# Kernel optimization log

Measured on AMD Instinct MI355X. Metric: run time of the kernel, lower is better.

## Reference

```python
import jax
import jax.numpy as jnp
from jax import lax
import numpy as np

D_MODEL = 1024
BATCH = 16
SEQ = 256
DEPTH = 4
DEC_BATCH = 4
DEC_SEQ = 2048
PAST_LEN = 256

GRID_W = 64
N_MIXERS = 3
N_POOL = len(range(0, DEPTH, N_MIXERS))
N_MLA = len(range(1, DEPTH, N_MIXERS))
N_NA = len(range(2, DEPTH, N_MIXERS))

POOL_WINDOWS = (2, 4, 8, 16)
POOL_GROUPS = len(POOL_WINDOWS)
POOL_GROUP_DIM = D_MODEL // POOL_GROUPS

MLA_HEADS = 8
QK_NOPE = 128
QK_ROPE = 64
V_HEAD = 128
Q_LORA = D_MODEL // 2
KV_LORA = D_MODEL // 4
MLA_WIDTH = MLA_HEADS * V_HEAD
MLA_SCALE = (QK_NOPE + QK_ROPE) ** -0.5

NA_HEADS = 16
NA_HEAD_DIM = 64
NA_WIDTH = NA_HEADS * NA_HEAD_DIM
NA_WIN_R = 8
NA_WIN_C = 16
NA_Q_COLS = 16
NA_K_COLS = 2 * NA_WIN_C
NA_SCALE = NA_HEAD_DIM ** -0.5

Q_BLOCK = 128
ROPE_BASE = 10000.0
LN_EPS = 1e-5
RMS_EPS = 1e-6
NEG_INF = -1e30
DEEPNORM_ALPHA = (2 * DEPTH) ** 0.25
DEEPNORM_BETA = (8 * DEPTH) ** -0.25


def layer_norm(x, g, b):
    xf = x.astype(jnp.float32)
    mu = jnp.mean(xf, -1, keepdims=True)
    var = jnp.mean(jnp.square(xf - mu), -1, keepdims=True)
    return ((xf - mu) * lax.rsqrt(var + LN_EPS) * g + b).astype(x.dtype)


def rms_norm(x, g):
    xf = x.astype(jnp.float32)
    return (xf * lax.rsqrt(jnp.mean(xf * xf, -1, keepdims=True) + RMS_EPS) * g).astype(x.dtype)


def adaln(cond, w, b):
    m = jax.nn.silu(cond) @ w + b
    return jnp.split(m[:, None, :], 3, axis=-1)


def axial_rope(x):
    L, dr = x.shape[1], x.shape[-1]
    nf = dr // 4
    inv = ROPE_BASE ** (-jnp.arange(nf, dtype=jnp.float32) / nf)
    t = jnp.arange(L)
    pos = jnp.stack([t // GRID_W, t % GRID_W], -1).astype(jnp.float32)
    ang = pos[:, :, None] * inv
    shape = (1, L) + (1,) * (x.ndim - 3) + (2, nf)
    cos = jnp.cos(ang).reshape(shape)
    sin = jnp.sin(ang).reshape(shape)
    xs = x.astype(jnp.float32).reshape(x.shape[:-1] + (2, 2 * nf))
    x1, x2 = jnp.split(xs, 2, axis=-1)
    out = jnp.concatenate([x1 * cos - x2 * sin, x1 * sin + x2 * cos], -1)
    return out.reshape(x.shape).astype(x.dtype)


def blocked_attention(q, k, v, scale):
    B, Lq, H, dk = q.shape
    nb = Lq // Q_BLOCK
    qb = q.reshape(B, nb, Q_BLOCK, H, dk).transpose(1, 0, 2, 3, 4)

    def one_block(qblk):
        s = jnp.einsum('bqhd,bkhd->bhqk', qblk, k).astype(jnp.float32) * scale
        p = jax.nn.softmax(s, axis=-1)
        return jnp.einsum('bhqk,bkhd->bqhd', p.astype(v.dtype), v)

    o = lax.map(one_block, qb)
    return o.transpose(1, 0, 2, 3, 4).reshape(B, Lq, H, v.shape[-1])


def pool_branch(h, w_in, w_grp, scale, w_out):
    u, z = jnp.split(h @ w_in, 2, axis=-1)
    B, L, _ = u.shape
    ug = u.reshape(B, L, POOL_GROUPS, POOL_GROUP_DIM).astype(jnp.float32)
    csum = jnp.concatenate([jnp.zeros_like(ug[:, :1]), jnp.cumsum(ug, axis=1)], axis=1)
    t = jnp.arange(L)[:, None]
    w = jnp.array(POOL_WINDOWS)[None, :]
    lo = jnp.clip(t - w // 2, 0, L)
    hi = jnp.clip(t + w - w // 2, 0, L)
    gi = jnp.arange(POOL_GROUPS)[None, :]
    win_sum = csum[:, hi, gi] - csum[:, lo, gi]
    cnt = (hi - lo).astype(jnp.float32)[None, :, :, None]
    mixed = (win_sum / cnt - ug).astype(h.dtype)
    mixed = jnp.einsum('blgc,gcd->blgd', mixed, w_grp).reshape(B, L, D_MODEL) * scale
    return (mixed * jax.nn.silu(z)) @ w_out


def mla_inputs(h, w_in, q_norm, w_uq, kv_norm):
    B, L, _ = h.shape
    cq, ckv, kr, z = jnp.split(h @ w_in, [Q_LORA, Q_LORA + KV_LORA, Q_LORA + KV_LORA + QK_ROPE], axis=-1)
    q = (rms_norm(cq, q_norm) @ w_uq).reshape(B, L, MLA_HEADS, QK_NOPE + QK_ROPE)
    return q, rms_norm(ckv, kv_norm), kr, z


def mla_keys_values(ckv, kr, w_ukv):
    B, L, _ = ckv.shape
    kv = (ckv @ w_ukv).reshape(B, L, MLA_HEADS, QK_NOPE + V_HEAD)
    k_nope, v = jnp.split(kv, [QK_NOPE], axis=-1)
    k = jnp.concatenate([k_nope, jnp.broadcast_to(kr[:, :, None, :], (B, L, MLA_HEADS, QK_ROPE))], axis=-1)
    return k, v


def mla_context(h, w_in, q_norm, w_uq, kv_norm, w_ukv, w_out):
    B, L, _ = h.shape
    q, ckv, kr, z = mla_inputs(h, w_in, q_norm, w_uq, kv_norm)
    k, v = mla_keys_values(ckv, kr, w_ukv)
    o = blocked_attention(q, k, v, MLA_SCALE)
    y = (o.reshape(B, L, MLA_WIDTH) * jax.nn.silu(z)) @ w_out
    return y, ckv, kr


def mla_latent(h, ckv_ctx, kr_ctx, w_in, q_norm, w_uq, kv_norm, w_ukv, w_out):
    B, L, _ = h.shape
    q, ckv, kr, z = mla_inputs(h, w_in, q_norm, w_uq, kv_norm)
    q = jnp.concatenate([q[..., :QK_NOPE], axial_rope(q[..., QK_NOPE:])], axis=-1)
    k_ctx, v_ctx = mla_keys_values(ckv_ctx, kr_ctx, w_ukv)
    k_lat, v_lat = mla_keys_values(ckv, axial_rope(kr), w_ukv)
    k = jnp.concatenate([k_ctx, k_lat], axis=1)
    v = jnp.concatenate([v_ctx, v_lat], axis=1)
    o = blocked_attention(q, k, v, MLA_SCALE)
    return (o.reshape(B, L, MLA_WIDTH) * jax.nn.silu(z)) @ w_out


def na_inputs(h, w_in):
    B, L, _ = h.shape
    q, k, v, z = jnp.split(h @ w_in, 4, axis=-1)
    shp = (B, L, NA_HEADS, NA_HEAD_DIM)
    return q.reshape(shp), k.reshape(shp), v.reshape(shp), z


def na_context(h, w_in, w_out):
    B, L, _ = h.shape
    q, k, v, z = na_inputs(h, w_in)
    o = blocked_attention(q, k, v, NA_SCALE)
    y = (o.reshape(B, L, NA_WIDTH) * jax.nn.silu(z)) @ w_out
    return y, k, v


def neighbourhood_attention(q, k, v, k_ctx, v_ctx, rpb):
    B, L, H, dh = q.shape
    rows = L // GRID_W
    kr = min(NA_WIN_R, rows)
    ncb = GRID_W // NA_Q_COLS
    qcols = np.arange(GRID_W).reshape(ncb, NA_Q_COLS)
    cstart = np.clip(qcols - NA_WIN_C // 2, 0, GRID_W - NA_WIN_C)
    bstart = np.clip(np.arange(ncb) * NA_Q_COLS - NA_WIN_C // 2, 0, GRID_W - NA_K_COLS)
    kcols = bstart[:, None] + np.arange(NA_K_COLS)
    col_valid = (kcols[:, None, :] >= cstart[:, :, None]) & (kcols[:, None, :] < cstart[:, :, None] + NA_WIN_C)
    dc_idx = np.clip(kcols[:, None, :] - qcols[:, :, None] + NA_WIN_C - 1, 0, 2 * NA_WIN_C - 2)
    qg = q.reshape(B, rows, GRID_W, H, dh).transpose(1, 0, 2, 3, 4)
    kg = k.reshape(B, rows, GRID_W, H, dh)
    vg = v.reshape(B, rows, GRID_W, H, dh)
    n_loc = kr * NA_K_COLS

    def row_block(args):
        r, q_r = args
        rs = jnp.clip(r - kr // 2, 0, rows - kr)
        kb = lax.dynamic_slice_in_dim(kg, rs, kr, axis=1)[:, :, kcols]
        vb = lax.dynamic_slice_in_dim(vg, rs, kr, axis=1)[:, :, kcols]
        qb = q_r.reshape(B, ncb, NA_Q_COLS, H, dh)
        s_loc = jnp.einsum('bjqhd,bajkhd->bhjqak', qb, kb).astype(jnp.float32) * NA_SCALE
        dr_idx = rs + jnp.arange(kr) - r + NA_WIN_R - 1
        bias = rpb[:, dr_idx[:, None, None, None], dc_idx[None]]
        s_loc = s_loc + bias.transpose(0, 2, 3, 1, 4)[None].astype(jnp.float32)
        s_loc = jnp.where(col_valid[None, None, :, :, None, :], s_loc, NEG_INF)
        s_loc = s_loc.reshape(B, H, ncb, NA_Q_COLS, n_loc)
        s_ctx = jnp.einsum('bjqhd,bchd->bhjqc', qb, k_ctx).astype(jnp.float32) * NA_SCALE
        p = jax.nn.softmax(jnp.concatenate([s_loc, s_ctx], axis=-1), axis=-1).astype(v.dtype)
        p_loc = p[..., :n_loc].reshape(B, H, ncb, NA_Q_COLS, kr, NA_K_COLS)
        o = jnp.einsum('bhjqak,bajkhd->bjqhd', p_loc, vb) + jnp.einsum('bhjqc,bchd->bjqhd', p[..., n_loc:], v_ctx)
        return o.reshape(B, GRID_W, H, dh)

    o = lax.map(row_block, (jnp.arange(rows), qg))
    return o.transpose(1, 0, 2, 3, 4).reshape(B, L, H * dh)


def na_latent(h, k_ctx, v_ctx, w_in, rpb, w_out):
    q, k, v, z = na_inputs(h, w_in)
    o = neighbourhood_attention(q, k, v, k_ctx, v_ctx, rpb)
    return (o * jax.nn.silu(z)) @ w_out


def setup_inputs(seed: int = 0) -> dict:
    key = jax.random.key(seed)
    ks = jax.random.split(key, 25)
    f32 = jnp.float32
    nrm = lambda k, shape, s=1.0: jax.random.normal(k, shape, f32) * s
    D = D_MODEL
    return {
        'x_prompt': nrm(ks[0], (BATCH, SEQ, D)),
        'x_sample': nrm(ks[1], (DEC_BATCH, DEC_SEQ, D)),
        'cache_mla_ckv': nrm(ks[2], (DEC_BATCH, N_MLA, PAST_LEN, KV_LORA)),
        'cache_mla_krope': nrm(ks[3], (DEC_BATCH, N_MLA, PAST_LEN, QK_ROPE)),
        'cache_na_k': nrm(ks[4], (DEC_BATCH, N_NA, PAST_LEN, NA_HEADS, NA_HEAD_DIM)),
        'cache_na_v': nrm(ks[5], (DEC_BATCH, N_NA, PAST_LEN, NA_HEADS, NA_HEAD_DIM)),
        'c': nrm(ks[6], (DEC_BATCH, D)),
        'c_ctx': nrm(ks[7], (D,)),
        'ada_w': nrm(ks[8], (DEPTH, D, 3 * D), 0.5 * D ** -0.5),
        'ada_b': nrm(ks[9], (DEPTH, 3 * D), 0.02),
        'ln_g': 1.0 + nrm(ks[10], (DEPTH, D), 0.02),
        'ln_b': nrm(ks[11], (DEPTH, D), 0.02),
        'pool_w_in': nrm(ks[12], (N_POOL, D, 2 * D), D ** -0.5),
        'pool_w_grp': nrm(ks[13], (N_POOL, POOL_GROUPS, POOL_GROUP_DIM, POOL_GROUP_DIM), POOL_GROUP_DIM ** -0.5),
        'pool_scale': 1.0 + nrm(ks[14], (N_POOL, D), 0.02),
        'pool_w_out': nrm(ks[15], (N_POOL, D, D), DEEPNORM_BETA * D ** -0.5),
        'mla_w_in': nrm(ks[16], (N_MLA, D, Q_LORA + KV_LORA + QK_ROPE + MLA_WIDTH), D ** -0.5),
        'mla_q_norm': 1.0 + nrm(ks[17], (N_MLA, Q_LORA), 0.02),
        'mla_w_uq': nrm(ks[18], (N_MLA, Q_LORA, MLA_HEADS * (QK_NOPE + QK_ROPE)), Q_LORA ** -0.5),
        'mla_kv_norm': 1.0 + nrm(ks[19], (N_MLA, KV_LORA), 0.02),
        'mla_w_ukv': nrm(ks[20], (N_MLA, KV_LORA, MLA_HEADS * (QK_NOPE + V_HEAD)), KV_LORA ** -0.5),
        'mla_w_out': nrm(ks[21], (N_MLA, MLA_WIDTH, D), DEEPNORM_BETA * MLA_WIDTH ** -0.5),
        'na_w_in': nrm(ks[22], (N_NA, D, 4 * NA_WIDTH), D ** -0.5),
        'na_rpb': nrm(ks[23], (N_NA, NA_HEADS, 2 * NA_WIN_R - 1, 2 * NA_WIN_C - 1), 0.1),
        'na_w_out': nrm(ks[24], (N_NA, NA_WIDTH, D), DEEPNORM_BETA * NA_WIDTH ** -0.5),
    }


def reference(x_prompt, x_sample, cache_mla_ckv, cache_mla_krope, cache_na_k, cache_na_v, c, c_ctx,
              ada_w, ada_b, ln_g, ln_b, pool_w_in, pool_w_grp, pool_scale, pool_w_out,
              mla_w_in, mla_q_norm, mla_w_uq, mla_kv_norm, mla_w_ukv, mla_w_out,
              na_w_in, na_rpb, na_w_out):
    yp = x_prompt
    ys = x_sample
# ... rest of the reference not shown
```

## Files before the change

kernel.hip:

```cpp
#include <hip/hip_runtime.h>
#include <hip/hip_cooperative_groups.h>
#include <stdint.h>
#include <string.h>
#include <stdio.h>
namespace cg = cooperative_groups;

#ifndef MULTI_LAUNCH
#define MULTI_LAUNCH 0
#endif

typedef __attribute__((ext_vector_type(8))) short bf16x8;
typedef __attribute__((ext_vector_type(4))) float f32x4;
typedef __attribute__((ext_vector_type(16))) float f32x16;
typedef __attribute__((ext_vector_type(4))) uint32_t u32x4;
typedef unsigned short u16;
#define DI __device__ __forceinline__
#define MFMA32(a, b, c) __builtin_amdgcn_mfma_f32_32x32x16_bf16((a), (b), (c), 0, 0, 0)
#define MFMA16(a, b, c) __builtin_amdgcn_mfma_f32_16x16x32_bf16((a), (b), (c), 0, 0, 0)

constexpr int TC = 4096, TL = 8192, T = 12288;
constexpr int KVR = 4096 + 4 * 2304;
constexpr float LOG2E = 1.4426950408889634f;
constexpr float ALPHA = 1.681792830507429f;
constexpr float MLA_QS = 0.07216878364870323f * LOG2E;
constexpr float NA_QS = 0.125f * LOG2E;
constexpr int SMEM_BYTES = 81920;
constexpr int NPHASE = 22;

constexpr size_t OUT_YS = 4194304, OUT_CKV = 12582912, OUT_KR = 13631488, OUT_NAK = 13893632, OUT_NAV = 18087936;

struct MatDesc { const float* src; u16* dst; int K, Nsrc, Ndst, tile0, ld, pad; };

struct Params {
  const float *x_prompt, *x_sample, *cache_ckv, *cache_kr, *cache_nak, *cache_nav, *c, *c_ctx, *ada_w, *ada_b, *ln_g, *ln_b;
  const float *pool_scale, *mla_q_norm, *mla_kv_norm, *na_rpb;
  float* out;
  float* mod;
  u16 *H, *SZ, *GO, *WinU;
  const float* pool_w_in;
  u16 *Wpin, *Wgrp, *Wpout, *Wmin, *Wuq, *Wukv, *Wmout, *Wnin, *Wnout;
  u16 *U, *MIX, *PM;
  float* RAW; u16 *AO, *CQN, *CKVN, *KR, *Q, *KN, *VT;
  u16 *NQ, *NK, *NVT, *NAO;
  unsigned* bar;
  MatDesc mats[18];
  int nmat_tiles; int pad0;
};

DI float bf2f(u16 v) { return __uint_as_float(((uint32_t)v) << 16); }
typedef __attribute__((ext_vector_type(2))) float f32x2;
typedef __attribute__((ext_vector_type(2))) __bf16 bf16x2_t;
DI uint32_t pk2(float a, float b) { f32x2 v = {a, b}; return __builtin_bit_cast(uint32_t, __builtin_convertvector(v, bf16x2_t)); }
DI u16 f2bf(float x) { return (u16)(pk2(x, x) & 0xffffu); }
DI float silu(float v) { return v / (1.f + __expf(-v)); }
DI int cond_of(int t) { return t < TC ? 0 : 1 + ((t - TC) >> 11); }
DI int kvrow_of(int t) { return t < TC ? t : TC + ((t - TC) >> 11) * 2304 + 256 + ((t - TC) & 2047); }
DI int perm16(int key) { const int k = key & 15; return (key & ~15) | (k & 3) | ((k >> 1) & 4) | ((k << 1) & 8); }
DI float wave_sum(float v) {
#pragma unroll
  for (int o = 32; o >= 1; o >>= 1) v += __shfl_xor(v, o);
  return v;
}

#define XB_TMO      128
#define XB_XCNT(j)  (256  + 64 * (j))
#define XB_XSUB(j)  (1280 + 64 * (j))
#define XB_XGEN(j)  (2304 + 64 * (j))
#define XB_TOP      3328
#define XB_TOPGEN   3392
#define XCD_BAR_WORDS 3456
#define XB_SPIN_CAP (1u << 22)
#define LAS __attribute__((address_space(3)))
DI unsigned xb_ld(unsigned* p) { return __hip_atomic_load(p, __ATOMIC_RELAXED, __HIP_MEMORY_SCOPE_AGENT); }
DI unsigned xb_add(unsigned* p, unsigned v) { return __hip_atomic_fetch_add(p, v, __ATOMIC_RELAXED, __HIP_MEMORY_SCOPE_AGENT); }
DI unsigned xb_xcc_id() { return (unsigned)__builtin_amdgcn_s_getreg((3 << 11) | 20) & 0xFu; }
#define XB_SPIN(cond, bar) do { unsigned _sp = 0; while (cond) { __builtin_amdgcn_s_sleep(1); \
    if ((++_sp & 255u) == 0u) { if (xb_ld(&(bar)[XB_TMO])) break; if (_sp > XB_SPIN_CAP) { atomicAdd(&(bar)[XB_TMO], 1u); break; } } } } while (0)
struct XcdBarrier { unsigned* bar; unsigned x; unsigned nloc, nx; };
DI XcdBarrier xcd_barrier_post(unsigned* bar) {
  XcdBarrier b; b.bar = bar; b.x = xb_xcc_id(); b.nloc = 0u; b.nx = 0u;
  if (threadIdx.x == 0) (void)xb_add(&bar[XB_XCNT(b.x)], 1u);
  return b;
}
DI void xcd_barrier_complete(unsigned* bar, unsigned x, unsigned& nloc, unsigned& nx) {
  const unsigned G = gridDim.x * gridDim.y * gridDim.z;
  unsigned sum, cnt, mine, sp = 0u;
// ... 325 lines not shown
  DI void operator()(int m, int nb, int lh, const f32x16& a) const {
    const int head = nb >> 8, off = nb & 255;
    if (off < 128) {
#pragma unroll
      for (int g = 0; g < 4; g++) {
        uint2 v; v.x = pk2(a[4 * g], a[4 * g + 1]); v.y = pk2(a[4 * g + 2], a[4 * g + 3]);
        *(uint2*)(KN + (size_t)m * 1024 + head * 128 + off + 8 * g + 4 * lh) = v;
      }
    } else {
      size_t base; int Lk, key;
      if (m < TC) { base = (size_t)(m >> 8) * (8 * 128 * 256); Lk = 256; key = m & 255; }
      else { const int r2 = m - TC; const int b = r2 / 2304; key = r2 - b * 2304; Lk = 2304; base = (size_t)16 * 8 * 128 * 256 + (size_t)b * (8 * 128 * 2304); }
      u16* vp = VT + base + (size_t)(head * 128 + off - 128) * Lk + perm16(key);
#pragma unroll
      for (int g = 0; g < 4; g++)
#pragma unroll
        for (int e = 0; e < 4; e++) vp[(size_t)(8 * g + 4 * lh + e) * Lk] = f2bf(a[4 * g + e]);
    }
  }
};
struct EpiNaG1 {
  u16 *NQ, *NK, *NVT, *SZ; float *st_k, *st_v;
  static constexpr bool HAS_VT = true;
  DI bool is_vt(int nb) const { return nb >= 2048 && nb < 3072; }
  DI bool vt_perm(int mb) const { return mb < TC; }
  DI bool vt_rows(int mb) const { return mb < TC; }
  DI void row4(int m, int n, const float4& a) const {
    if (n < 1024) {
      uint2 v; v.x = pk2(a.x * NA_QS, a.y * NA_QS); v.y = pk2(a.z * NA_QS, a.w * NA_QS);
      *(uint2*)(NQ + (size_t)m * 1024 + n) = v;
    } else if (n < 2048) {
      uint2 v; v.x = pk2(a.x, a.y); v.y = pk2(a.z, a.w);
      *(uint2*)(NK + (size_t)kvrow_of(m) * 1024 + (n - 1024)) = v;
      if (m < TC) *(float4*)(st_k + (size_t)m * 1024 + (n - 1024)) = a;
    } else if (n < 3072) {
      if (m < TC) *(float4*)(st_v + (size_t)m * 1024 + (n - 2048)) = a;
    } else {
      uint2 v; v.x = pk2(silu(a.x), silu(a.y)); v.y = pk2(silu(a.z), silu(a.w));
      *(uint2*)(SZ + (size_t)m * 1024 + (n - 3072)) = v;
    }
  }
  DI void vt8(int mb, int n, int pos, const float* v) const {
    const int c0 = n - 2048;
    size_t base; int Lk, key0;
    if (mb < TC) { base = (size_t)(mb >> 8) * (1024 * 256); Lk = 256; key0 = mb & 255; }
    else { const int b = (mb - TC) >> 11; key0 = 256 + ((mb - TC) & 2047); Lk = 2304; base = (size_t)16 * 1024 * 256 + (size_t)b * (1024 * 2304); }
    uint4 w; w.x = pk2(v[0], v[1]); w.y = pk2(v[2], v[3]); w.z = pk2(v[4], v[5]); w.w = pk2(v[6], v[7]);
    *(uint4*)(NVT + base + (size_t)c0 * Lk + key0 + pos) = w;
  }
  DI void operator()(int m, int nb, int lh, const f32x16& a) const {
    if (nb < 1024) {
#pragma unroll
      for (int g = 0; g < 4; g++) {
        uint2 v; v.x = pk2(a[4 * g] * NA_QS, a[4 * g + 1] * NA_QS); v.y = pk2(a[4 * g + 2] * NA_QS, a[4 * g + 3] * NA_QS);
        *(uint2*)(NQ + (size_t)m * 1024 + nb + 8 * g + 4 * lh) = v;
      }
    } else if (nb < 2048) {
      const size_t kr = (size_t)kvrow_of(m) * 1024 + (nb - 1024);
#pragma unroll
      for (int g = 0; g < 4; g++) {
        uint2 v; v.x = pk2(a[4 * g], a[4 * g + 1]); v.y = pk2(a[4 * g + 2], a[4 * g + 3]);
        *(uint2*)(NK + kr + 8 * g + 4 * lh) = v;
        if (m < TC) { float4 r; r.x = a[4 * g]; r.y = a[4 * g + 1]; r.z = a[4 * g + 2]; r.w = a[4 * g + 3];
          *(float4*)(st_k + (size_t)m * 1024 + (nb - 1024) + 8 * g + 4 * lh) = r; }
      }
    } else if (nb < 3072) {
      const int c0 = nb - 2048;
      size_t base; int Lk, key;
      if (m < TC) { base = (size_t)(m >> 8) * (1024 * 256); Lk = 256; key = perm16(m & 255); }
// ... 418 lines not shown
    else asm volatile("s_waitcnt vmcnt(0)" ::: "memory");
    asm volatile("s_waitcnt lgkmcnt(0)" ::: "memory");
    __builtin_amdgcn_s_barrier();
  }
  l += __shfl_xor(l, 32);
  const float inv = 1.f / l;
  const u16* szrow = p.SZ + (size_t)t * 1024 + h * 64;
  u16* orow = p.NAO + (size_t)t * 1024 + h * 64;
#pragma unroll
  for (int d = 0; d < 2; d++)
#pragma unroll
    for (int g = 0; g < 4; g++) {
      const int d0 = d * 32 + 8 * g + 4 * lh;
      const uint2 z = *(const uint2*)(szrow + d0);
      uint2 v;
      v.x = pk2(o[d][4 * g] * inv * bf2f((u16)(z.x & 0xffff)), o[d][4 * g + 1] * inv * bf2f((u16)(z.x >> 16)));
      v.y = pk2(o[d][4 * g + 2] * inv * bf2f((u16)(z.y & 0xffff)), o[d][4 * g + 3] * inv * bf2f((u16)(z.y >> 16)));
      *(uint2*)(orow + d0) = v;
    }
}

DI void ph_prep(const Params& p, char* smem) {
  const int tid = threadIdx.x;
  const int ntr = p.nmat_tiles;
  const int ntot = ntr + 192 + 128;
  for (int tile = blockIdx.x; tile < ntot; tile += gridDim.x) {
    __syncthreads();
    if (tile >= 192 && tile < 320) {
      const int ct = tile - 192, j = ct >> 6, r0 = (ct & 63) * 16;
      const float* sp = p.pool_w_in + (size_t)j * 1024 * 2048 + (size_t)r0 * 2048 + tid * 4;
      u16* dp = p.WinU + (size_t)j * 1024 * 1024 + (size_t)r0 * 1024 + tid * 4;
#pragma unroll 4
      for (int r = 0; r < 16; r++) {
        const float4 v = *(const float4*)(sp + (size_t)r * 2048);
        uint2 w; w.x = pk2(v.x, v.y); w.y = pk2(v.z, v.w);
        *(uint2*)(dp + (size_t)r * 1024) = w;
      }
    } else if (tile >= 320) {
      const int ttile = tile - 320;
      int mi = 0;
      for (int i = 1; i < 18; i++) if (ttile >= p.mats[i].tile0) mi = i;
      const float* src = p.mats[mi].src; u16* dst = p.mats[mi].dst;
      const int K = p.mats[mi].K, Nsrc = p.mats[mi].Nsrc, Ndst = p.mats[mi].Ndst;
      const int ldsrc = p.mats[mi].ld;
      const int lt = ttile - p.mats[mi].tile0;
      const int ntn = Ndst >> 6;
      const int kt = lt / ntn, nt = lt - kt * ntn;
      float* ts = (float*)smem;
#pragma unroll
      for (int i = 0; i < 4; i++) {
        const int k = i * 16 + (tid >> 4), n4 = (tid & 15) * 4, n = nt * 64 + n4;
        float4 v = {0.f, 0.f, 0.f, 0.f};
        if (n < Nsrc) v = *(const float4*)(src + (size_t)(kt * 64 + k) * ldsrc + n);
        ts[k * 65 + n4] = v.x; ts[k * 65 + n4 + 1] = v.y; ts[k * 65 + n4 + 2] = v.z; ts[k * 65 + n4 + 3] = v.w;
      }
      __syncthreads();
      const int n = tid >> 2, kc = (tid & 3) * 16;
      uint32_t w[8];
#pragma unroll
      for (int e = 0; e < 8; e++) w[e] = pk2(ts[(kc + 2 * e) * 65 + n], ts[(kc + 2 * e + 1) * 65 + n]);
      u16* dp = dst + (size_t)(nt * 64 + n) * K + kt * 64 + kc;
      uint4 v0; v0.x = w[0]; v0.y = w[1]; v0.z = w[2]; v0.w = w[3];
      uint4 v1; v1.x = w[4]; v1.y = w[5]; v1.z = w[6]; v1.w = w[7];
      *(uint4*)dp = v0; *(uint4*)(dp + 8) = v1;
    } else {
      const int at = tile;
      const int layer = at / 48, c0 = (at - layer * 48) * 64;
      float* sc = (float*)smem;
      float* red = sc + 5 * 1024;
      for (int i = tid; i < 5 * 1024; i += 256) {
        const int n = i >> 10, k = i & 1023;
        const float v = (n == 0) ? p.c_ctx[k] : p.c[(n - 1) * 1024 + k];
        sc[i] = silu(v);
      }
      __syncthreads();
      const int c4 = (tid & 15) * 4, kg = tid >> 4;
      float acc[5][4];
#pragma unroll
      for (int n = 0; n < 5; n++) { acc[n][0] = 0.f; acc[n][1] = 0.f; acc[n][2] = 0.f; acc[n][3] = 0.f; }
      const float* w = p.ada_w + (size_t)layer * 1024 * 3072 + c0 + c4;
#pragma unroll 4
      for (int kk = 0; kk < 64; kk++) {
        const int k = kg * 64 + kk;
        const float4 wv = *(const float4*)(w + (size_t)k * 3072);
#pragma unroll
        for (int n = 0; n < 5; n++) {
          const float s = sc[n * 1024 + k];
          acc[n][0] += s * wv.x; acc[n][1] += s * wv.y; acc[n][2] += s * wv.z; acc[n][3] += s * wv.w;
        }
      }
#pragma unroll
      for (int n = 0; n < 5; n++) {
        float4 r; r.x = acc[n][0]; r.y = acc[n][1]; r.z = acc[n][2]; r.w = acc[n][3];
        *(float4*)(red + (kg * 5 + n) * 64 + c4) = r;
      }
      __syncthreads();
      for (int o = tid; o < 320; o += 256) {
        const int n = o >> 6, cc = o & 63;
        float s = 0.f;
#pragma unroll
        for (int g = 0; g < 16; g++) s += red[(g * 5 + n) * 64 + cc];
        s += p.ada_b[layer * 3072 + c0 + cc];
        p.mod[(layer * 5 + n) * 3072 + c0 + cc] = s;
      }
    }
  }
}

DI void ph_h0(const Params& p) {
  for (int idx = blockIdx.x * 256 + threadIdx.x; idx < T * 128; idx += gridDim.x * 256) {
    const int t = idx >> 7, c0 = (idx & 127) * 8;
    const float* xr = (t < TC) ? p.x_prompt + (size_t)t * 1024 : p.x_sample + (size_t)(t - TC) * 1024;
    const float* md = p.mod + cond_of(t) * 3072;
    const float4 x0 = *(const float4*)(xr + c0), x1 = *(const float4*)(xr + c0 + 4);
    const float4 sh0 = *(const float4*)(md + c0), sh1 = *(const float4*)(md + c0 + 4);
    const float4 sc0 = *(const float4*)(md + 1024 + c0), sc1 = *(const float4*)(md + 1024 + c0 + 4);
    uint4 v;
// ... 87 lines not shown
    v[0] = pk2((sum[0] * ic - own[0]) * sc8[0] * zz[0], (sum[1] * ic - own[1]) * sc8[1] * zz[1]);
    v[1] = pk2((sum[2] * ic - own[2]) * sc8[2] * zz[2], (sum[3] * ic - own[3]) * sc8[3] * zz[3]);
    v[2] = pk2((sum[4] * ic - own[4]) * sc8[4] * zz[4], (sum[5] * ic - own[5]) * sc8[5] * zz[5]);
    v[3] = pk2((sum[6] * ic - own[6]) * sc8[6] * zz[6], (sum[7] * ic - own[7]) * sc8[7] * zz[7]);
    *(u32x4*)(p.PM + (size_t)(s0 + tt) * 1024 + c0) = v;
    if (e < 7) {
      float fo[8], fi[8]; unpack8(rows[e], fo); unpack8(rows[e + 2 * HW], fi);
#pragma unroll
      for (int k = 0; k < 8; k++) sum[k] += fi[k] - fo[k];
    }
  }
}
DI void ph_mix(const Params& p, int j) {
  const int wid = threadIdx.x >> 6;
  const float* scale = p.pool_scale + j * 1024;
  for (int item = blockIdx.x * 4 + wid; item < 768 * 4; item += gridDim.x * 4) {
    const int rpair = item >> 2, g = item & 3;
    if (g == 0) mix_item<1>(p, rpair, scale);
    else if (g == 1) mix_item<2>(p, rpair, scale);
    else if (g == 2) mix_item<4>(p, rpair, scale);
    else mix_item<8>(p, rpair, scale);
  }
}

DI void ph_pool_g2(const Params& p, int j, char* smem) {
  EpiPoolG2 epi{p.PM, p.SZ, p.pool_scale + j * 1024};
  for (int tile = blockIdx.x; tile < 64 * 8; tile += gridDim.x) {
    const int gn = tile / 64, mt = tile - gn * 64;
    const int g = gn >> 1, ns = gn & 1;
    gemm_tile<3>(p.MIX + g * 256, 1024, p.Wgrp + (size_t)(j * 4 + g) * 65536, 256, 256, mt * 192, ns * 128, g * 256, smem, epi);
  }
}

DI void ph_ln(const Params& p, int layer) {
  const int lane = threadIdx.x & 63, wid = threadIdx.x >> 6;
  const float* g = p.ln_g + layer * 1024;
  const float* bb = p.ln_b + layer * 1024;
  const int nw = gridDim.x * 4;
  for (int row0 = blockIdx.x * 4 + wid; row0 < T; row0 += 2 * nw) {
    const int row1 = row0 + nw;
    const bool has1 = row1 < T;
    const int r1 = has1 ? row1 : row0;
    float* xr0 = p.out + (size_t)row0 * 1024;
    float* xr1 = p.out + (size_t)r1 * 1024;
    const float* xi0 = (layer > 0) ? xr0 : ((row0 < TC) ? p.x_prompt + (size_t)row0 * 1024 : p.x_sample + (size_t)(row0 - TC) * 1024);
    const float* xi1 = (layer > 0) ? xr1 : ((r1 < TC) ? p.x_prompt + (size_t)r1 * 1024 : p.x_sample + (size_t)(r1 - TC) * 1024);
    float4 v0[4], v1[4];
#pragma unroll
    for (int i = 0; i < 4; i++) {
      v0[i] = *(const float4*)(xi0 + i * 256 + lane * 4); v1[i] = *(const float4*)(xi1 + i * 256 + lane * 4);
      const uint2 g0 = *(const uint2*)(p.GO + (size_t)row0 * 1024 + i * 256 + lane * 4);
      const uint2 g1 = *(const uint2*)(p.GO + (size_t)r1 * 1024 + i * 256 + lane * 4);
      v0[i].x = ALPHA * v0[i].x + bf2f((u16)(g0.x & 0xffff)); v0[i].y = ALPHA * v0[i].y + bf2f((u16)(g0.x >> 16));
      v0[i].z = ALPHA * v0[i].z + bf2f((u16)(g0.y & 0xffff)); v0[i].w = ALPHA * v0[i].w + bf2f((u16)(g0.y >> 16));
      v1[i].x = ALPHA * v1[i].x + bf2f((u16)(g1.x & 0xffff)); v1[i].y = ALPHA * v1[i].y + bf2f((u16)(g1.x >> 16));
      v1[i].z = ALPHA * v1[i].z + bf2f((u16)(g1.y & 0xffff)); v1[i].w = ALPHA * v1[i].w + bf2f((u16)(g1.y >> 16));
    }
    float s0 = 0.f, s1 = 0.f;
#pragma unroll
    for (int i = 0; i < 4; i++) { s0 += v0[i].x + v0[i].y + v0[i].z + v0[i].w; s1 += v1[i].x + v1[i].y + v1[i].z + v1[i].w; }
    const float mu0 = wave_sum(s0) * (1.f / 1024.f), mu1 = wave_sum(s1) * (1.f / 1024.f);
    float q0 = 0.f, q1 = 0.f;
#pragma unroll
    for (int i = 0; i < 4; i++) {
      v0[i].x -= mu0; v0[i].y -= mu0; v0[i].z -= mu0; v0[i].w -= mu0;
      v1[i].x -= mu1; v1[i].y -= mu1; v1[i].z -= mu1; v1[i].w -= mu1;
      q0 += v0[i].x * v0[i].x + v0[i].y * v0[i].y + v0[i].z * v0[i].z + v0[i].w * v0[i].w;
      q1 += v1[i].x * v1[i].x + v1[i].y * v1[i].y + v1[i].z * v1[i].z + v1[i].w * v1[i].w;
    }
    const float rs0 = rsqrtf(wave_sum(q0) * (1.f / 1024.f) + 1e-5f);
    const float rs1 = rsqrtf(wave_sum(q1) * (1.f / 1024.f) + 1e-5f);
    const float* md0 = p.mod + ((layer + 1) * 5 + cond_of(row0)) * 3072;
    const float* md1 = p.mod + ((layer + 1) * 5 + cond_of(has1 ? row1 : row0)) * 3072;
#pragma unroll
    for (int i = 0; i < 4; i++) {
      const int cc = i * 256 + lane * 4;
      const float4 gg = *(const float4*)(g + cc), be = *(const float4*)(bb + cc);
      float4 y0, y1;
      y0.x = v0[i].x * rs0 * gg.x + be.x; y0.y = v0[i].y * rs0 * gg.y + be.y; y0.z = v0[i].z * rs0 * gg.z + be.z; y0.w = v0[i].w * rs0 * gg.w + be.w;
      y1.x = v1[i].x * rs1 * gg.x + be.x; y1.y = v1[i].y * rs1 * gg.y + be.y; y1.z = v1[i].z * rs1 * gg.z + be.z; y1.w = v1[i].w * rs1 * gg.w + be.w;
      *(float4*)(xr0 + cc) = y0;
      if (has1) *(float4*)(xr1 + cc) = y1;
      if (layer < 3) {
        const float4 sh0 = *(const float4*)(md0 + cc), sc0 = *(const float4*)(md0 + 1024 + cc);
        const float4 sh1 = *(const float4*)(md1 + cc), sc1 = *(const float4*)(md1 + 1024 + cc);
        uint2 h0, h1;
        h0.x = pk2(y0.x * (1.f + sc0.x) + sh0.x, y0.y * (1.f + sc0.y) + sh0.y);
        h0.y = pk2(y0.z * (1.f + sc0.z) + sh0.z, y0.w * (1.f + sc0.w) + sh0.w);
        h1.x = pk2(y1.x * (1.f + sc1.x) + sh1.x, y1.y * (1.f + sc1.y) + sh1.y);
        h1.y = pk2(y1.z * (1.f + sc1.z) + sh1.z, y1.w * (1.f + sc1.w) + sh1.w);
        *(uint2*)(p.H + (size_t)row0 * 1024 + cc) = h0;
        if (has1) *(uint2*)(p.H + (size_t)row1 * 1024 + cc) = h1;
      }
    }
  }
}

DI void ph_mla_norm(const Params& p) {
  const int lane = threadIdx.x & 63, wid = threadIdx.x >> 6;
  for (int row = blockIdx.x * 4 + wid; row < T + 1024; row += gridDim.x * 4) {
    if (row < T) {
      const float* rr = p.RAW + (size_t)row * 768;
      const float4 a0 = *(const float4*)(rr + lane * 8), a1 = *(const float4*)(rr + lane * 8 + 4);
      const float4 k0 = *(const float4*)(rr + 512 + lane * 4);
      float s1 = a0.x * a0.x + a0.y * a0.y + a0.z * a0.z + a0.w * a0.w + a1.x * a1.x + a1.y * a1.y + a1.z * a1.z + a1.w * a1.w;
      float s2 = k0.x * k0.x + k0.y * k0.y + k0.z * k0.z + k0.w * k0.w;
      const float r1 = rsqrtf(wave_sum(s1) * (1.f / 512.f) + 1e-6f);
      const float r2 = rsqrtf(wave_sum(s2) * (1.f / 256.f) + 1e-6f);
      const float4 g0 = *(const float4*)(p.mla_q_norm + lane * 8), g1 = *(const float4*)(p.mla_q_norm + lane * 8 + 4);
      uint4 v;
      v.x = pk2(a0.x * r1 * g0.x, a0.y * r1 * g0.y); v.y = pk2(a0.z * r1 * g0.z, a0.w * r1 * g0.w);
      v.z = pk2(a1.x * r1 * g1.x, a1.y * r1 * g1.y); v.w = pk2(a1.z * r1 * g1.z, a1.w * r1 * g1.w);
      *(uint4*)(p.CQN + (size_t)row * 512 + lane * 8) = v;
      const float4 kg = *(const float4*)(p.mla_kv_norm + lane * 4);
      float4 kn; kn.x = k0.x * r2 * kg.x; kn.y = k0.y * r2 * kg.y; kn.z = k0.z * r2 * kg.z; kn.w = k0.w * r2 * kg.w;
      uint2 kv; kv.x = pk2(kn.x, kn.y); kv.y = pk2(kn.z, kn.w);
      *(uint2*)(p.CKVN + (size_t)kvrow_of(row) * 256 + lane * 4) = kv;
      if (row < TC) *(float4*)(p.out + OUT_CKV + (size_t)row * 256 + lane * 4) = kn;
    } else {
      const int cr = row - T, b = cr >> 8, pp = cr & 255;
      const size_t kvr = (size_t)TC + b * 2304 + pp;
      const float4 k0 = *(const float4*)(p.cache_ckv + (size_t)cr * 256 + lane * 4);
      uint2 kv; kv.x = pk2(k0.x, k0.y); kv.y = pk2(k0.z, k0.w);
      *(uint2*)(p.CKVN + kvr * 256 + lane * 4) = kv;
      p.KR[kvr * 64 + lane] = f2bf(p.cache_kr[(size_t)cr * 64 + lane]);
    }
  }
}

DI void ph_mla_g2(const Params& p, char* smem) {
  EpiMlaQ eq{p.Q};
  EpiMlaKV ekv{p.KN, p.VT};
  const int G = gridDim.x, b = blockIdx.x;
  const int nq = 64 * 12, nkv = 104 * 16;
  const int nq2 = nq - G > 0 ? nq - G : 0;
  for (int qt = b; qt < nq; qt += G) {
    const int nt = qt / 64, mt = qt - nt * 64;
    gemm_tile<3>(p.CQN, 512, p.Wuq, 512, 512, mt * 192, nt * 128, 0, smem, eq);
  }
  int k0, kstep, kend;
  if (b < nq2) { k0 = b; kstep = nq2; kend = 2 * nq2; }
  else { k0 = 2 * nq2 + (b - nq2); kstep = G - nq2; kend = nkv; }
  if (nq2 == 0 || 2 * nq2 > nkv) { k0 = b; kstep = G; kend = nkv; }
  for (int kt = k0; kt < kend; kt += kstep) {
    const int nt = kt / 104, mt = kt - nt * 104;
    gemm_tile<2, EpiMlaKV, true>(p.CKVN, 256, p.Wukv, 256, 256, mt * 128, nt * 128, 0, smem, ekv);
  }
}

DI void ph_mla_attn(const Params& p, char* smem) {
  const int wid = threadIdx.x >> 6, l31 = threadIdx.x & 31;
  for (int u = blockIdx.x; u < 768; u += gridDim.x) {
    int t0, kvrow0, nkeys, Lk, h; size_t vbase;
    if (u < 512) {
      const int xcd = u & 7, slot = u >> 3; const int pair = xcd * 4 + (slot >> 4); const int qb = slot & 15;
      const int b = pair >> 3; h = pair & 7;
      t0 = TC + b * 2048 + qb * 128 + wid * 32; kvrow0 = TC + b * 2304; nkeys = 2304; Lk = 2304;
      vbase = (size_t)16 * 8 * 128 * 256 + (size_t)b * (8 * 128 * 2304) + (size_t)h * 128 * 2304;
    } else {
      const int v = u - 512; const int b = v >> 4; h = (v >> 1) & 7; const int qb = v & 1;
      t0 = b * 256 + qb * 128 + wid * 32; kvrow0 = b * 256; nkeys = 256; Lk = 256;
      vbase = (size_t)b * (8 * 128 * 256) + (size_t)h * 128 * 256;
    }
    const int t = t0 + l31;
    attn_dense_block<8, 4, 4>(smem, p.Q + (size_t)t * 1536 + h * 192, p.KN + (size_t)kvrow0 * 1024 + h * 128, 1024,
                             p.KR + (size_t)kvrow0 * 64, p.VT + vbase, Lk, nkeys,
                             p.SZ + (size_t)t * 1024 + h * 128, p.AO + (size_t)t * 1024 + h * 128);
  }
}

DI void ph_na_g1(const Params& p, char* smem) {
  EpiNaG1 epi{p.NQ, p.NK, p.NVT, p.SZ, p.out + OUT_NAK, p.out + OUT_NAV};
  const int n1 = 64 * 32;
  for (int tile = blockIdx.x; tile < n1 + 64; tile += gridDim.x) {
    if (tile < n1) {
      const int nt = tile / 64, mt = tile - nt * 64;
      gemm_tile<3, EpiNaG1, true>(p.H, 1024, p.Wnin, 1024, 1024, mt * 192, nt * 128, 0, smem, epi);
    } else {
      const int ct = tile - n1;
      const int b = ct >> 4, p0 = (ct & 15) * 16;
      const int c4 = threadIdx.x * 4;
      const size_t kvb = (size_t)TC + b * 2304;
      u16* vtb = p.NVT + (size_t)16 * 1024 * 256 + (size_t)b * (1024 * 2304);
      float vv[4][16];
#pragma unroll
      for (int i = 0; i < 16; i++) {
        const size_t src = ((size_t)(b * 256 + p0 + i)) * 1024 + c4;
        const float4 k = *(const float4*)(p.cache_nak + src);
        uint2 kv; kv.x = pk2(k.x, k.y); kv.y = pk2(k.z, k.w);
        *(uint2*)(p.NK + (kvb + p0 + i) * 1024 + c4) = kv;
        const float4 v = *(const float4*)(p.cache_nav + src);
        vv[0][i] = v.x; vv[1][i] = v.y; vv[2][i] = v.z; vv[3][i] = v.w;
      }
#pragma unroll
      for (int e = 0; e < 4; e++) {
        uint4 w0, w1;
        w0.x = pk2(vv[e][0], vv[e][1]); w0.y = pk2(vv[e][2], vv[e][3]); w0.z = pk2(vv[e][4], vv[e][5]); w0.w = pk2(vv[e][6], vv[e][7]);
        w1.x = pk2(vv[e][8], vv[e][9]); w1.y = pk2(vv[e][10], vv[e][11]); w1.z = pk2(vv[e][12], vv[e][13]); w1.w = pk2(vv[e][14], vv[e][15]);
        u16* dp = vtb + (size_t)(c4 + e) * 2304 + p0;
        *(uint4*)dp = w0; *(uint4*)(dp + 8) = w1;
      }
    }
  }
}

DI void ph_na_attn(const Params& p, char* smem) {
  const int wid = threadIdx.x >> 6, l31 = threadIdx.x & 31;
  for (int u = blockIdx.x; u < 1024 + 512; u += gridDim.x) {
    if (u < 1024) {
      const int xcd = u & 7, slot = u >> 3;
      const int pair = xcd * 8 + (slot >> 4), rpair = slot & 15;
      attn_na_block(p, smem, pair >> 4, pair & 15, rpair);
    } else {
      const int v = u - 1024;
      const int b = v >> 5, h = (v >> 1) & 15, qb = v & 1;
      const int t = b * 256 + qb * 128 + wid * 32 + l31;
      attn_dense_block<4, 0, 2>(smem, p.NQ + (size_t)t * 1024 + h * 64, p.NK + (size_t)(b * 256) * 1024 + h * 64, 1024, nullptr,
                               p.NVT + (size_t)b * (1024 * 256) + (size_t)h * 64 * 256, 256, 256,
                               p.SZ + (size_t)t * 1024 + h * 64, p.NAO + (size_t)t * 1024 + h * 64);
    }
  }
}

template <int ph>
// ... 48 lines not shown
  RUN_PH(0) RUN_PH(1) RUN_PH(2) RUN_PH(3) RUN_PH(5) RUN_PH(6) RUN_PH(7) RUN_PH(8) RUN_PH(9) RUN_PH(10)
  RUN_PH(11) RUN_PH(12) RUN_PH(13) RUN_PH(14) RUN_PH(15) RUN_PH(16) RUN_PH(17) RUN_PH(18) RUN_PH(20) RUN_PH(21)
}

extern "C" void kernel_launch(void* const* d_in, const int* in_sizes, int n_in, void* d_out, int out_size, void* d_ws, size_t ws_size,
                              hipStream_t stream) {
  Params p;
  memset(&p, 0, sizeof(p));
  const float* const* in = (const float* const*)d_in;
  p.x_prompt = in[0]; p.x_sample = in[1]; p.cache_ckv = in[2]; p.cache_kr = in[3]; p.cache_nak = in[4]; p.cache_nav = in[5];
  p.c = in[6]; p.c_ctx = in[7]; p.ada_w = in[8]; p.ada_b = in[9]; p.ln_g = in[10]; p.ln_b = in[11];
  const float* pool_w_in = in[12]; const float* pool_w_grp = in[13]; p.pool_scale = in[14]; const float* pool_w_out = in[15];
  const float* mla_w_in = in[16]; p.mla_q_norm = in[17]; const float* mla_w_uq = in[18]; p.mla_kv_norm = in[19];
  const float* mla_w_ukv = in[20]; const float* mla_w_out = in[21]; const float* na_w_in = in[22]; p.na_rpb = in[23];
  const float* na_w_out = in[24];
  p.out = (float*)d_out;

  char* ws = (char*)d_ws;
  size_t off = 0;
  auto take = [&](size_t bytes) { char* r = ws + off; off += (bytes + 255) & ~(size_t)255; return r; };
  p.bar = (unsigned*)take(XCD_BAR_WORDS * 4);
  p.mod = (float*)take((size_t)4 * 5 * 3072 * 4);
  p.Wpin = (u16*)take((size_t)2 * 2048 * 1024 * 2);
  p.Wgrp = (u16*)take((size_t)8 * 65536 * 2);
  p.Wpout = (u16*)take((size_t)2 * 1024 * 1024 * 2);
  p.Wmin = (u16*)take((size_t)1920 * 1024 * 2);
  p.Wuq = (u16*)take((size_t)1536 * 512 * 2);
  p.Wukv = (u16*)take((size_t)2048 * 256 * 2);
  p.Wmout = (u16*)take((size_t)1024 * 1024 * 2);
  p.Wnin = (u16*)take((size_t)4096 * 1024 * 2);
  p.Wnout = (u16*)take((size_t)1024 * 1024 * 2);
  p.H = (u16*)take((size_t)T * 1024 * 2);
  p.SZ = (u16*)take((size_t)T * 1024 * 2);
  p.GO = (u16*)take((size_t)T * 1024 * 2);
  p.WinU = (u16*)take((size_t)2 * 1024 * 1024 * 2);
  p.pool_w_in = pool_w_in;
  const size_t arena0 = off;
  p.U = (u16*)take((size_t)T * 1024 * 2);
  p.MIX = (u16*)take((size_t)T * 1024 * 2);
  p.PM = (u16*)take((size_t)T * 1024 * 2);
  off = arena0;
  p.RAW = (float*)take((size_t)T * 768 * 4);
  p.AO = (u16*)p.RAW;
  p.CQN = (u16*)take((size_t)T * 512 * 2);
  p.CKVN = (u16*)take((size_t)KVR * 256 * 2);
  p.KR = (u16*)take((size_t)KVR * 64 * 2);
  p.Q = (u16*)take((size_t)T * 1536 * 2);
  p.KN = (u16*)take((size_t)KVR * 1024 * 2);
  p.VT = (u16*)take((size_t)KVR * 1024 * 2);
  off = arena0;
  p.NQ = (u16*)take((size_t)T * 1024 * 2);
  p.NK = (u16*)take((size_t)KVR * 1024 * 2);
  p.NVT = (u16*)take((size_t)KVR * 1024 * 2);
  p.NAO = (u16*)take((size_t)T * 1024 * 2);

  int nm = 0, tiles = 0;
  auto add = [&](const float* src, u16* dst, int K, int Nsrc, int Ndst, int ld = 0) {
    p.mats[nm].src = src; p.mats[nm].dst = dst; p.mats[nm].K = K; p.mats[nm].Nsrc = Nsrc; p.mats[nm].Ndst = Ndst; p.mats[nm].tile0 = tiles; p.mats[nm].ld = ld ? ld : Nsrc;
    tiles += (K / 64) * (Ndst / 64); nm++;
  };
  for (int j = 0; j < 2; j++) add(pool_w_in + (size_t)j * 1024 * 2048 + 1024, p.Wpin + (size_t)j * 2048 * 1024 + (size_t)1024 * 1024, 1024, 1024, 1024, 2048);
  for (int j = 0; j < 8; j++) add(pool_w_grp + (size_t)j * 65536, p.Wgrp + (size_t)j * 65536, 256, 256, 256);
  for (int j = 0; j < 2; j++) add(pool_w_out + (size_t)j * 1024 * 1024, p.Wpout + (size_t)j * 1024 * 1024, 1024, 1024, 1024);
  add(mla_w_in, p.Wmin, 1024, 1856, 1920);
  add(mla_w_uq, p.Wuq, 512, 1536, 1536);
  add(mla_w_ukv, p.Wukv, 256, 2048, 2048);
  add(mla_w_out, p.Wmout, 1024, 1024, 1024);
  add(na_w_in, p.Wnin, 1024, 4096, 4096);
  add(na_w_out, p.Wnout, 1024, 1024, 1024);
  p.nmat_tiles = tiles;

  (void)hipMemsetAsync(p.bar, 0, XCD_BAR_WORDS * 4, stream);
// ... 20 lines not shown
```

Measured before the change: 1.043 ms.

## Keep residual stream in bf16 scratch and use nontemporal loads/stores for streaming data

The intermediate residual stream between layers now lives in a bf16 buffer XB instead of being written as fp32 to the output and read back, which halves that traffic; only the last layer writes fp32 output. GO is aliased onto MIX's arena slot. Many one-shot streams (weight conversion, cache reads, state outputs) now use nontemporal loads and stores to avoid polluting cache. The MLA KV split condition is also changed to a G != 512 check. Keeping the residual in bf16 between layers loses precision, and the GO/MIX aliasing risks overlap if both are live at once.

```diff
diff --git a/kernel.hip b/kernel.hip
--- a/kernel.hip
+++ b/kernel.hip
@@ -36,7 +36,7 @@
   const float *pool_scale, *mla_q_norm, *mla_kv_norm, *na_rpb;
   float* out;
   float* mod;
-  u16 *H, *SZ, *GO, *WinU;
+  u16 *H, *SZ, *GO, *WinU, *XB;
   const float* pool_w_in;
   u16 *Wpin, *Wgrp, *Wpout, *Wmin, *Wuq, *Wukv, *Wmout, *Wnin, *Wnout;
   u16 *U, *MIX, *PM;
@@ -52,6 +52,28 @@
 typedef __attribute__((ext_vector_type(2))) __bf16 bf16x2_t;
 DI uint32_t pk2(float a, float b) { f32x2 v = {a, b}; return __builtin_bit_cast(uint32_t, __builtin_convertvector(v, bf16x2_t)); }
 DI u16 f2bf(float x) { return (u16)(pk2(x, x) & 0xffffu); }
+DI float4 ldnt4(const float* p) {
+  typedef __attribute__((ext_vector_type(4))) float f4;
+  const f4 v = __builtin_nontemporal_load((const f4*)p);
+  float4 r; r.x = v[0]; r.y = v[1]; r.z = v[2]; r.w = v[3];
+  return r;
+}
+DI uint2 ldnt2u(const void* p) {
+  typedef __attribute__((ext_vector_type(2))) uint32_t u2;
+  const u2 v = __builtin_nontemporal_load((const u2*)p);
+  uint2 r; r.x = v[0]; r.y = v[1];
+  return r;
+}
+DI void stnt4(float* p, const float4& a) {
+  typedef __attribute__((ext_vector_type(4))) float f4;
+  f4 v; v[0] = a.x; v[1] = a.y; v[2] = a.z; v[3] = a.w;
+  __builtin_nontemporal_store(v, (f4*)p);
+}
+DI void stnt2u(void* p, const uint2& a) {
+  typedef __attribute__((ext_vector_type(2))) uint32_t u2;
+  u2 v; v[0] = a.x; v[1] = a.y;
+  __builtin_nontemporal_store(v, (u2*)p);
+}
 DI float silu(float v) { return v / (1.f + __expf(-v)); }
 DI int cond_of(int t) { return t < TC ? 0 : 1 + ((t - TC) >> 11); }
 DI int kvrow_of(int t) { return t < TC ? t : TC + ((t - TC) >> 11) * 2304 + 256 + ((t - TC) & 2047); }
@@ -443,9 +465,9 @@
     } else if (n < 2048) {
       uint2 v; v.x = pk2(a.x, a.y); v.y = pk2(a.z, a.w);
       *(uint2*)(NK + (size_t)kvrow_of(m) * 1024 + (n - 1024)) = v;
-      if (m < TC) *(float4*)(st_k + (size_t)m * 1024 + (n - 1024)) = a;
+      if (m < TC) stnt4(st_k + (size_t)m * 1024 + (n - 1024), a);
     } else if (n < 3072) {
-      if (m < TC) *(float4*)(st_v + (size_t)m * 1024 + (n - 2048)) = a;
+      if (m < TC) stnt4(st_v + (size_t)m * 1024 + (n - 2048), a);
     } else {
       uint2 v; v.x = pk2(silu(a.x), silu(a.y)); v.y = pk2(silu(a.z), silu(a.w));
       *(uint2*)(SZ + (size_t)m * 1024 + (n - 3072)) = v;
@@ -930,7 +952,7 @@
       u16* dp = p.WinU + (size_t)j * 1024 * 1024 + (size_t)r0 * 1024 + tid * 4;
 #pragma unroll 4
       for (int r = 0; r < 16; r++) {
-        const float4 v = *(const float4*)(sp + (size_t)r * 2048);
+        const float4 v = ldnt4(sp + (size_t)r * 2048);
         uint2 w; w.x = pk2(v.x, v.y); w.y = pk2(v.z, v.w);
         *(uint2*)(dp + (size_t)r * 1024) = w;
       }
@@ -949,7 +971,7 @@
       for (int i = 0; i < 4; i++) {
         const int k = i * 16 + (tid >> 4), n4 = (tid & 15) * 4, n = nt * 64 + n4;
         float4 v = {0.f, 0.f, 0.f, 0.f};
-        if (n < Nsrc) v = *(const float4*)(src + (size_t)(kt * 64 + k) * ldsrc + n);
+        if (n < Nsrc) v = ldnt4(src + (size_t)(kt * 64 + k) * ldsrc + n);
         ts[k * 65 + n4] = v.x; ts[k * 65 + n4 + 1] = v.y; ts[k * 65 + n4 + 2] = v.z; ts[k * 65 + n4 + 3] = v.w;
       }
       __syncthreads();
@@ -980,7 +1002,7 @@
 #pragma unroll 4
       for (int kk = 0; kk < 64; kk++) {
         const int k = kg * 64 + kk;
-        const float4 wv = *(const float4*)(w + (size_t)k * 3072);
+        const float4 wv = ldnt4(w + (size_t)k * 3072);
 #pragma unroll
         for (int n = 0; n < 5; n++) {
           const float s = sc[n * 1024 + k];
@@ -1134,6 +1156,53 @@
   }
 }
 
+DI void ln_load_row(const Params& p, int layer, int row, int lane, float* v) {
+#pragma unroll
+  for (int i = 0; i < 2; i++) {
+    const int cc = i * 512 + lane * 8;
+    float x[8];
+    if (layer == 0) {
+      const float* xi = (row < TC) ? p.x_prompt + (size_t)row * 1024 : p.x_sample + (size_t)(row - TC) * 1024;
+      const float4 a = ldnt4(xi + cc), b = ldnt4(xi + cc + 4);
+      x[0] = a.x; x[1] = a.y; x[2] = a.z; x[3] = a.w; x[4] = b.x; x[5] = b.y; x[6] = b.z; x[7] = b.w;
+    } else {
+      unpack8(*(const u32x4*)(p.XB + (size_t)row * 1024 + cc), x);
+    }
+    float g[8];
+    unpack8(__builtin_nontemporal_load((const u32x4*)(p.GO + (size_t)row * 1024 + cc)), g);
+#pragma unroll
+    for (int k = 0; k < 8; k++) v[i * 8 + k] = ALPHA * x[k] + g[k];
+  }
+}
+DI void ln_store_row(const Params& p, int layer, int row, int lane, const float* v, float rstd, const float* g, const float* bb) {
+  const float* md = p.mod + ((layer + 1) * 5 + cond_of(row)) * 3072;
+#pragma unroll
+  for (int i = 0; i < 2; i++) {
+    const int cc = i * 512 + lane * 8;
+    const float4 g0 = *(const float4*)(g + cc), g1 = *(const float4*)(g + cc + 4);
+    const float4 b0 = *(const float4*)(bb + cc), b1 = *(const float4*)(bb + cc + 4);
+    float y[8];
+    y[0] = v[i * 8 + 0] * rstd * g0.x + b0.x; y[1] = v[i * 8 + 1] * rstd * g0.y + b0.y;
+    y[2] = v[i * 8 + 2] * rstd * g0.z + b0.z; y[3] = v[i * 8 + 3] * rstd * g0.w + b0.w;
+    y[4] = v[i * 8 + 4] * rstd * g1.x + b1.x; y[5] = v[i * 8 + 5] * rstd * g1.y + b1.y;
+    y[6] = v[i * 8 + 6] * rstd * g1.z + b1.z; y[7] = v[i * 8 + 7] * rstd * g1.w + b1.w;
+    if (layer == 3) {
+      float4 o0, o1; o0.x = y[0]; o0.y = y[1]; o0.z = y[2]; o0.w = y[3]; o1.x = y[4]; o1.y = y[5]; o1.z = y[6]; o1.w = y[7];
+      stnt4(p.out + (size_t)row * 1024 + cc, o0); stnt4(p.out + (size_t)row * 1024 + cc + 4, o1);
+    } else {
+      u32x4 q; q[0] = pk2(y[0], y[1]); q[1] = pk2(y[2], y[3]); q[2] = pk2(y[4], y[5]); q[3] = pk2(y[6], y[7]);
+      __builtin_nontemporal_store(q, (u32x4*)(p.XB + (size_t)row * 1024 + cc));
+      const float4 sh0 = *(const float4*)(md + cc), sh1 = *(const float4*)(md + cc + 4);
+      const float4 sc0 = *(const float4*)(md + 1024 + cc), sc1 = *(const float4*)(md + 1024 + cc + 4);
+      u32x4 h;
+      h[0] = pk2(y[0] * (1.f + sc0.x) + sh0.x, y[1] * (1.f + sc0.y) + sh0.y);
+      h[1] = pk2(y[2] * (1.f + sc0.z) + sh0.z, y[3] * (1.f + sc0.w) + sh0.w);
+      h[2] = pk2(y[4] * (1.f + sc1.x) + sh1.x, y[5] * (1.f + sc1.y) + sh1.y);
+      h[3] = pk2(y[6] * (1.f + sc1.z) + sh1.z, y[7] * (1.f + sc1.w) + sh1.w);
+      *(u32x4*)(p.H + (size_t)row * 1024 + cc) = h;
+    }
+  }
+}
 DI void ph_ln(const Params& p, int layer) {
   const int lane = threadIdx.x & 63, wid = threadIdx.x >> 6;
   const float* g = p.ln_g + layer * 1024;
@@ -1143,58 +1212,20 @@
     const int row1 = row0 + nw;
     const bool has1 = row1 < T;
     const int r1 = has1 ? row1 : row0;
-    float* xr0 = p.out + (size_t)row0 * 1024;
-    float* xr1 = p.out + (size_t)r1 * 1024;
-    const float* xi0 = (layer > 0) ? xr0 : ((row0 < TC) ? p.x_prompt + (size_t)row0 * 1024 : p.x_sample + (size_t)(row0 - TC) * 1024);
-    const float* xi1 = (layer > 0) ? xr1 : ((r1 < TC) ? p.x_prompt + (size_t)r1 * 1024 : p.x_sample + (size_t)(r1 - TC) * 1024);
-    float4 v0[4], v1[4];
-#pragma unroll
-    for (int i = 0; i < 4; i++) {
-      v0[i] = *(const float4*)(xi0 + i * 256 + lane * 4); v1[i] = *(const float4*)(xi1 + i * 256 + lane * 4);
-      const uint2 g0 = *(const uint2*)(p.GO + (size_t)row0 * 1024 + i * 256 + lane * 4);
-      const uint2 g1 = *(const uint2*)(p.GO + (size_t)r1 * 1024 + i * 256 + lane * 4);
-      v0[i].x = ALPHA * v0[i].x + bf2f((u16)(g0.x & 0xffff)); v0[i].y = ALPHA * v0[i].y + bf2f((u16)(g0.x >> 16));
-      v0[i].z = ALPHA * v0[i].z + bf2f((u16)(g0.y & 0xffff)); v0[i].w = ALPHA * v0[i].w + bf2f((u16)(g0.y >> 16));
-      v1[i].x = ALPHA * v1[i].x + bf2f((u16)(g1.x & 0xffff)); v1[i].y = ALPHA * v1[i].y + bf2f((u16)(g1.x >> 16));
-      v1[i].z = ALPHA * v1[i].z + bf2f((u16)(g1.y & 0xffff)); v1[i].w = ALPHA * v1[i].w + bf2f((u16)(g1.y >> 16));
-    }
+    float v0[16], v1[16];
+    ln_load_row(p, layer, row0, lane, v0);
+    ln_load_row(p, layer, r1, lane, v1);
     float s0 = 0.f, s1 = 0.f;
 #pragma unroll
-    for (int i = 0; i < 4; i++) { s0 += v0[i].x + v0[i].y + v0[i].z + v0[i].w; s1 += v1[i].x + v1[i].y + v1[i].z + v1[i].w; }
+    for (int k = 0; k < 16; k++) { s0 += v0[k]; s1 += v1[k]; }
     const float mu0 = wave_sum(s0) * (1.f / 1024.f), mu1 = wave_sum(s1) * (1.f / 1024.f);
     float q0 = 0.f, q1 = 0.f;
 #pragma unroll
-    for (int i = 0; i < 4; i++) {
-      v0[i].x -= mu0; v0[i].y -= mu0; v0[i].z -= mu0; v0[i].w -= mu0;
-      v1[i].x -= mu1; v1[i].y -= mu1; v1[i].z -= mu1; v1[i].w -= mu1;
-      q0 += v0[i].x * v0[i].x + v0[i].y * v0[i].y + v0[i].z * v0[i].z + v0[i].w * v0[i].w;
-      q1 += v1[i].x * v1[i].x + v1[i].y * v1[i].y + v1[i].z * v1[i].z + v1[i].w * v1[i].w;
-    }
+    for (int k = 0; k < 16; k++) { v0[k] -= mu0; v1[k] -= mu1; q0 += v0[k] * v0[k]; q1 += v1[k] * v1[k]; }
     const float rs0 = rsqrtf(wave_sum(q0) * (1.f / 1024.f) + 1e-5f);
     const float rs1 = rsqrtf(wave_sum(q1) * (1.f / 1024.f) + 1e-5f);
-    const float* md0 = p.mod + ((layer + 1) * 5 + cond_of(row0)) * 3072;
-    const float* md1 = p.mod + ((layer + 1) * 5 + cond_of(has1 ? row1 : row0)) * 3072;
-#pragma unroll
-    for (int i = 0; i < 4; i++) {
-      const int cc = i * 256 + lane * 4;
-      const float4 gg = *(const float4*)(g + cc), be = *(const float4*)(bb + cc);
-      float4 y0, y1;
-      y0.x = v0[i].x * rs0 * gg.x + be.x; y0.y = v0[i].y * rs0 * gg.y + be.y; y0.z = v0[i].z * rs0 * gg.z + be.z; y0.w = v0[i].w * rs0 * gg.w + be.w;
-      y1.x = v1[i].x * rs1 * gg.x + be.x; y1.y = v1[i].y * rs1 * gg.y + be.y; y1.z = v1[i].z * rs1 * gg.z + be.z; y1.w = v1[i].w * rs1 * gg.w + be.w;
-      *(float4*)(xr0 + cc) = y0;
-      if (has1) *(float4*)(xr1 + cc) = y1;
-      if (layer < 3) {
-        const float4 sh0 = *(const float4*)(md0 + cc), sc0 = *(const float4*)(md0 + 1024 + cc);
-        const float4 sh1 = *(const float4*)(md1 + cc), sc1 = *(const float4*)(md1 + 1024 + cc);
-        uint2 h0, h1;
-        h0.x = pk2(y0.x * (1.f + sc0.x) + sh0.x, y0.y * (1.f + sc0.y) + sh0.y);
-        h0.y = pk2(y0.z * (1.f + sc0.z) + sh0.z, y0.w * (1.f + sc0.w) + sh0.w);
-        h1.x = pk2(y1.x * (1.f + sc1.x) + sh1.x, y1.y * (1.f + sc1.y) + sh1.y);
-        h1.y = pk2(y1.z * (1.f + sc1.z) + sh1.z, y1.w * (1.f + sc1.w) + sh1.w);
-        *(uint2*)(p.H + (size_t)row0 * 1024 + cc) = h0;
-        if (has1) *(uint2*)(p.H + (size_t)row1 * 1024 + cc) = h1;
-      }
-    }
+    ln_store_row(p, layer, row0, lane, v0, rs0, g, bb);
+    if (has1) ln_store_row(p, layer, row1, lane, v1, rs1, g, bb);
   }
 }
 
@@ -1203,8 +1234,8 @@
   for (int row = blockIdx.x * 4 + wid; row < T + 1024; row += gridDim.x * 4) {
     if (row < T) {
       const float* rr = p.RAW + (size_t)row * 768;
-      const float4 a0 = *(const float4*)(rr + lane * 8), a1 = *(const float4*)(rr + lane * 8 + 4);
-      const float4 k0 = *(const float4*)(rr + 512 + lane * 4);
+      const float4 a0 = ldnt4(rr + lane * 8), a1 = ldnt4(rr + lane * 8 + 4);
+      const float4 k0 = ldnt4(rr + 512 + lane * 4);
       float s1 = a0.x * a0.x + a0.y * a0.y + a0.z * a0.z + a0.w * a0.w + a1.x * a1.x + a1.y * a1.y + a1.z * a1.z + a1.w * a1.w;
       float s2 = k0.x * k0.x + k0.y * k0.y + k0.z * k0.z + k0.w * k0.w;
       const float r1 = rsqrtf(wave_sum(s1) * (1.f / 512.f) + 1e-6f);
@@ -1218,11 +1249,11 @@
       float4 kn; kn.x = k0.x * r2 * kg.x; kn.y = k0.y * r2 * kg.y; kn.z = k0.z * r2 * kg.z; kn.w = k0.w * r2 * kg.w;
       uint2 kv; kv.x = pk2(kn.x, kn.y); kv.y = pk2(kn.z, kn.w);
       *(uint2*)(p.CKVN + (size_t)kvrow_of(row) * 256 + lane * 4) = kv;
-      if (row < TC) *(float4*)(p.out + OUT_CKV + (size_t)row * 256 + lane * 4) = kn;
+      if (row < TC) stnt4(p.out + OUT_CKV + (size_t)row * 256 + lane * 4, kn);
     } else {
       const int cr = row - T, b = cr >> 8, pp = cr & 255;
       const size_t kvr = (size_t)TC + b * 2304 + pp;
-      const float4 k0 = *(const float4*)(p.cache_ckv + (size_t)cr * 256 + lane * 4);
+      const float4 k0 = ldnt4(p.cache_ckv + (size_t)cr * 256 + lane * 4);
       uint2 kv; kv.x = pk2(k0.x, k0.y); kv.y = pk2(k0.z, k0.w);
       *(uint2*)(p.CKVN + kvr * 256 + lane * 4) = kv;
       p.KR[kvr * 64 + lane] = f2bf(p.cache_kr[(size_t)cr * 64 + lane]);
@@ -1243,7 +1274,7 @@
   int k0, kstep, kend;
   if (b < nq2) { k0 = b; kstep = nq2; kend = 2 * nq2; }
   else { k0 = 2 * nq2 + (b - nq2); kstep = G - nq2; kend = nkv; }
-  if (nq2 == 0 || 2 * nq2 > nkv) { k0 = b; kstep = G; kend = nkv; }
+  if (G != 512) { k0 = b; kstep = G; kend = nkv; }
   for (int kt = k0; kt < kend; kt += kstep) {
     const int nt = kt / 104, mt = kt - nt * 104;
     gemm_tile<2, EpiMlaKV, true>(p.CKVN, 256, p.Wukv, 256, 256, mt * 128, nt * 128, 0, smem, ekv);
@@ -1288,10 +1319,10 @@
 #pragma unroll
       for (int i = 0; i < 16; i++) {
         const size_t src = ((size_t)(b * 256 + p0 + i)) * 1024 + c4;
-        const float4 k = *(const float4*)(p.cache_nak + src);
+        const float4 k = ldnt4(p.cache_nak + src);
         uint2 kv; kv.x = pk2(k.x, k.y); kv.y = pk2(k.z, k.w);
         *(uint2*)(p.NK + (kvb + p0 + i) * 1024 + c4) = kv;
-        const float4 v = *(const float4*)(p.cache_nav + src);
+        const float4 v = ldnt4(p.cache_nav + src);
         vv[0][i] = v.x; vv[1][i] = v.y; vv[2][i] = v.z; vv[3][i] = v.w;
       }
 #pragma unroll
@@ -1406,12 +1437,13 @@
   p.Wnout = (u16*)take((size_t)1024 * 1024 * 2);
   p.H = (u16*)take((size_t)T * 1024 * 2);
   p.SZ = (u16*)take((size_t)T * 1024 * 2);
-  p.GO = (u16*)take((size_t)T * 1024 * 2);
+  p.XB = (u16*)take((size_t)T * 1024 * 2);
   p.WinU = (u16*)take((size_t)2 * 1024 * 1024 * 2);
   p.pool_w_in = pool_w_in;
   const size_t arena0 = off;
   p.U = (u16*)take((size_t)T * 1024 * 2);
   p.MIX = (u16*)take((size_t)T * 1024 * 2);
+  p.GO = p.MIX;
   p.PM = (u16*)take((size_t)T * 1024 * 2);
   off = arena0;
   p.RAW = (float*)take((size_t)T * 768 * 4);
```

After: 1.002 ms. -3.9%, faster.
